# Performance work log

Measured on AMD Instinct MI355X. Metric: run time of the kernel, lower is better.

The kernel has to match this reference:

```python
"""Hybrid decoder trunk: DEPTH layers, each = pre-RMSNorm -> three parallel causal token mixers
(stick-breaking attention, MoBA block-sparse attention, LongNet-style dilated sliding-window attention)
fed by one combined input projection, each branch projected to D_MODEL, merged with per-channel sigmoid
gates (Griffin-style), one output projection, residual; then pre-RMSNorm -> SwiGLU FFN, residual.

Inputs:  x (BATCH, SEQ, D_MODEL) float32 plus per-layer stacked parameters (leading DEPTH axis) and one
T5 relative-position bias table (N_BUCKETS, H_B + H_C) shared by all layers.
Output:  (BATCH, SEQ, D_MODEL).
"""
import math
import jax, jax.numpy as jnp
from jax import lax

D_MODEL = 2048
BATCH = 4
SEQ = 4096
DEPTH = 2

HEAD_DIM = 128
H_A = 4
H_B = 6
H_C = 6
N_HEADS = H_A + H_B + H_C
H_SOFT = H_B + H_C
MIX_WIDTH = N_HEADS * HEAD_DIM
N_BRANCH = 3
D_FF = -(-(8 * D_MODEL) // (3 * 256)) * 256
Q_BLOCK = 128
MOBA_BLOCK = 256
MOBA_TOPK = 3
MOBA_Q_CHUNK = 32
DILATIONS = ((128, 1), (512, 4), (2048, 16))
BAND_BLOCK = 128
N_BUCKETS = 32
MAX_DISTANCE = 2048
RMS_EPS = 1e-6
NEG_INF = -1e30


def rmsnorm(x, g):
    xf = x.astype(jnp.float32)
    y = xf * lax.rsqrt(jnp.mean(xf * xf, axis=-1, keepdims=True) + RMS_EPS)
    return (y * g.astype(jnp.float32)).astype(x.dtype)


def t5_bucket(dist):
    max_exact = N_BUCKETS // 2
    d = jnp.maximum(dist, 0)
    df = jnp.maximum(d, 1).astype(jnp.float32)
    large = max_exact + (jnp.log(df / max_exact) / math.log(MAX_DISTANCE / max_exact)
                         * (N_BUCKETS - max_exact)).astype(jnp.int32)
    large = jnp.minimum(large, N_BUCKETS - 1)
    return jnp.where(d < max_exact, d, large)


def stick_breaking_attention(q, k, v):
    B, H, S, hd = q.shape
    scale = hd ** -0.5
    kpos = jnp.arange(S)

    def block(i):
        t0 = i * Q_BLOCK
        qb = lax.dynamic_slice_in_dim(q, t0, Q_BLOCK, axis=2)
        z = jnp.einsum('bhqd,bhkd->bhqk', qb, k).astype(jnp.float32) * scale
        qpos = t0 + jnp.arange(Q_BLOCK)
        past = kpos[None, :] < qpos[:, None]
        log_beta = jax.nn.log_sigmoid(z)
        log_1mb = jnp.where(past, jax.nn.log_sigmoid(-z), 0.0)
        after = lax.cumsum(log_1mb, axis=3, reverse=True) - log_1mb
        w = jnp.where(past, jnp.exp(log_beta + after), 0.0)
        return jnp.einsum('bhqk,bhkd->bhqd', w.astype(v.dtype), v)

    out = lax.map(block, jnp.arange(S // Q_BLOCK))
    return jnp.moveaxis(out, 0, 2).reshape(B, H, S, hd)


def moba_attention(q, k, v, bias_table):
    B, H, S, hd = q.shape
    nb = -(-S // MOBA_BLOCK)
    s_pad = nb * MOBA_BLOCK
    pad = ((0, 0), (0, 0), (0, s_pad - S), (0, 0))
    kp, vp = jnp.pad(k, pad), jnp.pad(v, pad)
    kblk = kp.reshape(B, H, nb, MOBA_BLOCK, hd)
    vblk = vp.reshape(B, H, nb, MOBA_BLOCK, hd)
    scale = hd ** -0.5
    bias_hb = bias_table.T.astype(jnp.float32)
    n_sel = min(MOBA_TOPK, nb - 1)
    own_blk = jnp.arange(S) // MOBA_BLOCK
    if n_sel > 0:
        kmean = jnp.mean(kblk, axis=3)
        gate = jnp.einsum('bhsd,bhnd->bhsn', q, kmean).astype(jnp.float32)
        fully_past = jnp.arange(nb)[None, :] < own_blk[:, None]
        gate = jnp.where(fully_past, gate, NEG_INF)
        _, sel = lax.top_k(gate, n_sel)
        sel_ok = sel < own_blk[:, None]
    b_idx = jnp.arange(B)[:, None, None, None]
    h_idx = jnp.arange(H)[None, :, None, None]
    in_blk = jnp.arange(MOBA_BLOCK)

    def chunk(i):
        t0 = i * MOBA_Q_CHUNK
        qc = lax.dynamic_slice_in_dim(q, t0, MOBA_Q_CHUNK, axis=2)
        tq = t0 + jnp.arange(MOBA_Q_CHUNK)
        b0 = (t0 // MOBA_BLOCK) * MOBA_BLOCK
        k_own = lax.dynamic_slice_in_dim(kp, b0, MOBA_BLOCK, axis=2)
        v_own = lax.dynamic_slice_in_dim(vp, b0, MOBA_BLOCK, axis=2)
        dist = tq[:, None] - (b0 + in_blk)[None, :]
        l_own = jnp.einsum('bhqd,bhkd->bhqk', qc, k_own).astype(jnp.float32) * scale
        l_own = jnp.where(dist >= 0, l_own + bias_hb[:, t5_bucket(dist)], NEG_INF)
        if n_sel == 0:
            p = jax.nn.softmax(l_own, axis=-1).astype(v.dtype)
            return jnp.einsum('bhqk,bhkd->bhqd', p, v_own)
        sc = lax.dynamic_slice_in_dim(sel, t0, MOBA_Q_CHUNK, axis=2)
        ok = lax.dynamic_slice_in_dim(sel_ok, t0, MOBA_Q_CHUNK, axis=2)
        k_sel = kblk[b_idx, h_idx, sc]
        v_sel = vblk[b_idx, h_idx, sc]
        dist_sel = tq[:, None, None] - (sc[..., None] * MOBA_BLOCK + in_blk)
        l_sel = jnp.einsum('bhqd,bhqnkd->bhqnk', qc, k_sel).astype(jnp.float32) * scale
        l_sel = l_sel + bias_hb[h_idx[..., None], t5_bucket(dist_sel)]
        n_past = n_sel * MOBA_BLOCK
        l_sel = jnp.where(ok[..., None], l_sel, NEG_INF).reshape(B, H, MOBA_Q_CHUNK, n_past)
        p = jax.nn.softmax(jnp.concatenate([l_sel, l_own], axis=-1), axis=-1).astype(v.dtype)
        o = jnp.einsum('bhqk,bhqkd->bhqd', p[..., :n_past],
                       v_sel.reshape(B, H, MOBA_Q_CHUNK, n_past, hd))
        return o + jnp.einsum('bhqk,bhkd->bhqd', p[..., n_past:], v_own)

    out = lax.map(chunk, jnp.arange(S // MOBA_Q_CHUNK))
    return jnp.moveaxis(out, 0, 2).reshape(B, H, S, hd)


def dilated_attention(q, k, v, bias_table):
    B, H, S, hd = q.shape
    scale = hd ** -0.5
    bb = BAND_BLOCK
    qi = jnp.arange(bb)[:, None]
    kj = jnp.arange(2 * bb)[None, :]
    delta = qi + bb - kj
    outs, lses = [], []
    for window, r in DILATIONS:
        span = window // r
        L = S // r
        nb = -(-L // bb)
        Lp = nb * bb

        def to_sub(t):
            t = t.reshape(B, H, L, r, hd).swapaxes(2, 3)
            return jnp.pad(t, ((0, 0), (0, 0), (0, 0), (0, Lp - L), (0, 0)))

        def band(t):
            t = jnp.pad(to_sub(t), ((0, 0), (0, 0), (0, 0), (bb, 0), (0, 0))).reshape(B, H, r, nb + 1, bb, hd)
            return jnp.concatenate([t[:, :, :, :-1], t[:, :, :, 1:]], axis=4)

        qs = to_sub(q).reshape(B, H, r, nb, bb, hd)
        kb, vb = band(k), band(v)
        key_idx = (jnp.arange(nb)[:, None, None] - 1) * bb + kj[None]
        mask = (delta >= 0) & (delta <= span) & (key_idx >= 0)
        bias = jnp.transpose(bias_table[t5_bucket(delta * r)], (2, 0, 1)).astype(jnp.float32)
        logits = jnp.einsum('bhrnqd,bhrnkd->bhrnqk', qs, kb).astype(jnp.float32) * scale
        logits = jnp.where(mask, logits + bias[:, None, None], NEG_INF)
        m = jnp.max(logits, axis=-1, keepdims=True)
        p = jnp.exp(logits - m)
        den = jnp.sum(p, axis=-1, keepdims=True)
        o = jnp.einsum('bhrnqk,bhrnkd->bhrnqd', (p / den).astype(v.dtype), vb)
        lse = (m + jnp.log(den))[..., 0]

        def from_sub(t):
            t = t.reshape((B, H, r, Lp) + t.shape[5:])[:, :, :, :L]
            return jnp.swapaxes(t, 2, 3).reshape((B, H, S) + t.shape[4:])

        outs.append(from_sub(o))
        lses.append(from_sub(lse))
    w = jax.nn.softmax(jnp.stack(lses, axis=0), axis=0)
    return jnp.einsum('gbhs,gbhsd->bhsd', w.astype(v.dtype), jnp.stack(outs, axis=0))


def hybrid_layer(x, g_mix, w_in, q_gain, k_gain, w_branch, w_out, g_ffn, w_gu, w_down, rel_bias):
    B, S, _ = x.shape
    h = rmsnorm(x, g_mix)
    proj = h @ w_in
    qkv = proj[..., :3 * MIX_WIDTH].reshape(B, S, 3, N_HEADS, HEAD_DIM)
    qkv = jnp.transpose(qkv, (2, 0, 3, 1, 4))
    q, k, v = qkv[0], qkv[1], qkv[2]
    gates = jax.nn.sigmoid(proj[..., 3 * MIX_WIDTH:].astype(jnp.float32)).astype(x.dtype)
    gates = gates.reshape(B, S, N_BRANCH, D_MODEL)

    o_a = stick_breaking_attention(q[:, :H_A], k[:, :H_A], v[:, :H_A])
    qn = rmsnorm(q[:, H_A:], q_gain[:, None, :])
    kn = rmsnorm(k[:, H_A:], k_gain[:, None, :])
    o_b = moba_attention(qn[:, :H_B], kn[:, :H_B], v[:, H_A:H_A + H_B], rel_bias[:, :H_B])
    o_c = dilated_attention(qn[:, H_B:], kn[:, H_B:], v[:, H_A + H_B:], rel_bias[:, H_B:])

    def flat(o):
        return jnp.transpose(o, (0, 2, 1, 3)).reshape(B, S, -1)

    ea, eb = H_A * HEAD_DIM, (H_A + H_B) * HEAD_DIM
    merged = (gates[:, :, 0] * (flat(o_a) @ w_branch[:ea])
              + gates[:, :, 1] * (flat(o_b) @ w_branch[ea:eb])
              + gates[:, :, 2] * (flat(o_c) @ w_branch[eb:]))
    x = x + merged @ w_out

    h2 = rmsnorm(x, g_ffn)
    gu = h2 @ w_gu
    x = x + (jax.nn.silu(gu[..., :D_FF]) * gu[..., D_FF:]) @ w_down
    return x


def setup_inputs(seed: int = 0) -> dict:
    key = jax.random.key(seed)
    ks = jax.random.split(key, 11)

    def nrm(k, shape, s):
        return jax.random.normal(k, shape, jnp.float32) * s

    return {
        'x': nrm(ks[0], (BATCH, SEQ, D_MODEL), 1.0),
        'g_mix': 1.0 + nrm(ks[1], (DEPTH, D_MODEL), 0.02),
        'w_in': nrm(ks[2], (DEPTH, D_MODEL, 3 * MIX_WIDTH + N_BRANCH * D_MODEL), D_MODEL ** -0.5),
        'q_gain': 1.0 + nrm(ks[3], (DEPTH, H_SOFT, HEAD_DIM), 0.02),
        'k_gain': 1.0 + nrm(ks[4], (DEPTH, H_SOFT, HEAD_DIM), 0.02),
        'w_branch': nrm(ks[5], (DEPTH, MIX_WIDTH, D_MODEL), (MIX_WIDTH / N_BRANCH) ** -0.5),
        'w_out': nrm(ks[6], (DEPTH, D_MODEL, D_MODEL), D_MODEL ** -0.5),
        'g_ffn': 1.0 + nrm(ks[7], (DEPTH, D_MODEL), 0.02),
        'w_gu': nrm(ks[8], (DEPTH, D_MODEL, 2 * D_FF), D_MODEL ** -0.5),
        'w_down': nrm(ks[9], (DEPTH, D_FF, D_MODEL), D_FF ** -0.5),
        'rel_bias': nrm(ks[10], (N_BUCKETS, H_SOFT), 0.5),
    }


def reference(x, g_mix, w_in, q_gain, k_gain, w_branch, w_out, g_ffn, w_gu, w_down, rel_bias):
    for l in range(DEPTH):
        x = hybrid_layer(x, g_mix[l], w_in[l], q_gain[l], k_gain[l], w_branch[l], w_out[l],
                         g_ffn[l], w_gu[l], w_down[l], rel_bias)
    return x
```

## Files before the change

### kernel.hip

```cpp
#include <hip/hip_runtime.h>
#include <hip/hip_cooperative_groups.h>
#include <cstdio>
#include <cstdint>
namespace cg = cooperative_groups;

#ifndef MK_DUP_PRO
#define MK_DUP_PRO 1
#define MK_DUP_BIG 1
#define MK_DUP_BR 1
#define MK_DUP_ATT 1
#define MK_DUP_SYNC 1
#endif
#ifndef MK_PH_END
#define MK_PH_END 15
#endif
#ifndef MK_COOP
#define MK_COOP 1
#endif

namespace pg8 {
#define PG8_LAS __attribute__((address_space(3)))
typedef unsigned short bf16_t;
typedef short bf16x8 __attribute__((ext_vector_type(8)));
typedef float f32x4 __attribute__((ext_vector_type(4)));
typedef unsigned u32x4 __attribute__((ext_vector_type(4)));
typedef unsigned u32x2 __attribute__((ext_vector_type(2)));
constexpr int BM = 256, BK = 64, HALF = 128, HTB = HALF * BK * 2, STAGE_BYTES = 8 * HTB, NXCD = 8, WGM = 8;

__host__ __device__ __forceinline__ int lds_byte(int r, int c) { const int st = (r >> 4) * 2 + (c >> 5), rr = r & 15, cc = c & 31, ob = rr * 64 + cc * 2; return st * 1024 + (ob ^ (((ob >> 9) & 1) << 5)); }
__host__ __device__ __forceinline__ void stage_rc(int b, int& R, int& C) { const int st = b / 1024, sb = b % 1024, swz = sb ^ (((sb >> 9) & 1) << 5); R = (st >> 1) * 16 + swz / 64; C = (st & 1) * 32 + (swz % 64) / 2; }
__host__ __device__ __forceinline__ int perm32(int rho) { const int n = rho >> 4, i = rho & 15; return 8 * (i >> 2) + 4 * n + (i & 3); }

struct Unit { int pm, pn; };
struct Gemm { const bf16_t* A; const bf16_t* Bt; int lda, ldb, M, N, K; };

struct StaticOrder {
    int nM, nN, nwg, G, c;
    __host__ __device__ void init(int M, int N, int G_, int c_) { nM = M / BM; nN = N / BM; nwg = nM * nN; G = G_; c = c_; }
    __host__ __device__ bool next(int i, Unit& u) const {
        const int L = i * G + c; if (L >= nwg) return false;
        int wgid = L; { const int q = nwg / NXCD, r = nwg % NXCD, xcd = wgid % NXCD, off = wgid / NXCD; wgid = (xcd < r ? xcd * (q + 1) : r * (q + 1) + (xcd - r) * q) + off; }
        const int nig = WGM * nN, gid = wgid / nig, fm = gid * WGM, gsz = (nM - fm) < WGM ? (nM - fm) : WGM;
        u.pm = fm + ((wgid % nig) % gsz); u.pn = (wgid % nig) / gsz; return true;
    }
};

typedef float f32x2c_t __attribute__((ext_vector_type(2))); typedef __bf16 bf16x2c_t __attribute__((ext_vector_type(2)));
__device__ __forceinline__ unsigned cvt_pk_bf16(float lo, float hi) { f32x2c_t v = {lo, hi}; bf16x2c_t b = __builtin_convertvector(v, bf16x2c_t); return __builtin_bit_cast(unsigned, b); }
__device__ __forceinline__ float bf_lo(unsigned w) { return __uint_as_float(w << 16); }
__device__ __forceinline__ float bf_hi(unsigned w) { return __uint_as_float(w & 0xffff0000u); }
__device__ __forceinline__ float sigmoidf_(float v) { return __builtin_amdgcn_rcpf(1.0f + __builtin_amdgcn_exp2f(v * -1.4426950408889634f)); }


struct EpiIn {
    static constexpr bool PERM = true;
    bf16_t* qkv; bf16_t* gates; const float* ss; const float* qg; const float* kg; float* kmean; PG8_LAS unsigned char* xl;
    __device__ __forceinline__ void operator()(const f32x4 (&acc)[2][2][4][2], const Unit& u, int wr, int wc, int fr, int fq) const {
        const int row0 = u.pm * BM + wr * 64 + fr; const bool isg = u.pn >= 24;
        bf16_t* base = isg ? gates : qkv; const int col0 = (isg ? u.pn - 24 : u.pn) * BM + wc * 32 + 8 * fq;
        float rsv[2][4];
#pragma unroll
        for (int ai = 0; ai < 2; ++ai)
#pragma unroll
            for (int m = 0; m < 4; ++m) rsv[ai][m] = ss[row0 + ai * HALF + m * 16];
#pragma unroll
        for (int ai = 0; ai < 2; ++ai)
#pragma unroll
            for (int m = 0; m < 4; ++m) rsv[ai][m] = rsqrtf(rsv[ai][m] * (1.0f / 2048.0f) + 1e-6f);
        const int sec = u.pn >> 3, hp = u.pn & 7; const bool soft = (u.pn < 16) && (hp >= 2);
        if (!soft) {
#pragma unroll
            for (int ai = 0; ai < 2; ++ai)
#pragma unroll
                for (int m = 0; m < 4; ++m) { const int row = row0 + ai * HALF + m * 16; const float rs = rsv[ai][m];
                    bf16_t* rowp = base + (size_t)row * 6144 + col0;
#pragma unroll
                    for (int bj = 0; bj < 2; ++bj) { f32x4 v0 = acc[ai][bj][m][0] * rs, v1 = acc[ai][bj][m][1] * rs;
                        if (isg) { v0 = (f32x4){sigmoidf_(v0[0]), sigmoidf_(v0[1]), sigmoidf_(v0[2]), sigmoidf_(v0[3])}; v1 = (f32x4){sigmoidf_(v1[0]), sigmoidf_(v1[1]), sigmoidf_(v1[2]), sigmoidf_(v1[3])}; }
                        u32x4 w; w.x = cvt_pk_bf16(v0[0], v0[1]); w.y = cvt_pk_bf16(v0[2], v0[3]); w.z = cvt_pk_bf16(v1[0], v1[1]); w.w = cvt_pk_bf16(v1[2], v1[3]);
                        *(u32x4*)(rowp + bj * HALF) = w; } }
            return;
        }
        PG8_LAS float* part = (PG8_LAS float*)xl; PG8_LAS float* colsum = (PG8_LAS float*)(xl + 8192);
#pragma unroll
        for (int ai = 0; ai < 2; ++ai)
#pragma unroll
            for (int m = 0; m < 4; ++m)
#pragma unroll
                for (int bj = 0; bj < 2; ++bj) { const f32x4 a0 = acc[ai][bj][m][0] * rsv[ai][m], a1 = acc[ai][bj][m][1] * rsv[ai][m];
                    float s = (a0[0] * a0[0] + a0[1] * a0[1]) + (a0[2] * a0[2] + a0[3] * a0[3]) + (a1[0] * a1[0] + a1[1] * a1[1]) + (a1[2] * a1[2] + a1[3] * a1[3]);
                    s += __shfl_xor(s, 16); s += __shfl_xor(s, 32);
                    if (fq == 0) part[((ai * HALF + wr * 64 + m * 16 + fr) * 2 + bj) * 4 + wc] = s; }
        asm volatile("s_waitcnt lgkmcnt(0)" ::: "memory"); __builtin_amdgcn_s_barrier(); asm volatile("" ::: "memory");
        const bool km = (sec == 1) && (hp <= 4);
        const float* gbase = (sec ? kg : qg) + (2 * hp - 4) * 128 + wc * 32 + 8 * fq;
        float gn[2][8], cs[2][8];
#pragma unroll
        for (int bj = 0; bj < 2; ++bj)
#pragma unroll
            for (int e = 0; e < 8; ++e) { gn[bj][e] = gbase[bj * 128 + e]; cs[bj][e] = 0.f; }
#pragma unroll
        for (int ai = 0; ai < 2; ++ai)
#pragma unroll
            for (int m = 0; m < 4; ++m) { const int rl = ai * HALF + wr * 64 + m * 16 + fr; bf16_t* rowp = base + (size_t)(u.pm * BM + rl) * 6144 + col0;
#pragma unroll
                for (int bj = 0; bj < 2; ++bj) { const f32x4 p = *(const PG8_LAS f32x4*)(part + (rl * 2 + bj) * 4);
                    const float sc = rsv[ai][m] * rsqrtf(((p[0] + p[1]) + (p[2] + p[3])) * (1.0f / 128.0f) + 1e-6f);
                    float r[8];
#pragma unroll
                    for (int e = 0; e < 4; ++e) { r[e] = acc[ai][bj][m][0][e] * sc * gn[bj][e]; r[4 + e] = acc[ai][bj][m][1][e] * sc * gn[bj][4 + e]; }
#pragma unroll
                    for (int e = 0; e < 8; ++e) cs[bj][e] += r[e];
                    u32x4 w; w.x = cvt_pk_bf16(r[0], r[1]); w.y = cvt_pk_bf16(r[2], r[3]); w.z = cvt_pk_bf16(r[4], r[5]); w.w = cvt_pk_bf16(r[6], r[7]);
                    *(u32x4*)(rowp + bj * HALF) = w; } }
        if (km) {
#pragma unroll
            for (int bj = 0; bj < 2; ++bj)
#pragma unroll
                for (int e = 0; e < 8; ++e) { float c = cs[bj][e]; c += __shfl_xor(c, 1); c += __shfl_xor(c, 2); c += __shfl_xor(c, 4); c += __shfl_xor(c, 8);
                    if (fr == 0) colsum[wr * 256 + bj * 128 + wc * 32 + 8 * fq + e] = c; }
            asm volatile("s_waitcnt lgkmcnt(0)" ::: "memory"); __builtin_amdgcn_s_barrier(); asm volatile("" ::: "memory");
            if (wr == 0) { const int c = wc * 64 + fq * 16 + fr;
                const int hs = 2 * hp - 4 + (c >> 7);
                kmean[((size_t)((u.pm >> 4) * 6 + hs) * 16 + (u.pm & 15)) * 128 + (c & 127)] = (colsum[c] + colsum[256 + c]) * (1.0f / 256.0f); }
        }
    }
};
struct EpiGU {
    static constexpr bool PERM = true;
    bf16_t* act; const float* ss;
    __device__ __forceinline__ void operator()(const f32x4 (&acc)[2][2][4][2], const Unit& u, int wr, int wc, int fr, int fq) const {
        const int row0 = u.pm * BM + wr * 64 + fr; const int col0 = u.pn * HALF + wc * 32 + 8 * fq;
        float ssv[2][4];
#pragma unroll
        for (int ai = 0; ai < 2; ++ai)
#pragma unroll
            for (int m = 0; m < 4; ++m) ssv[ai][m] = ss[row0 + ai * HALF + m * 16];
#pragma unroll
        for (int ai = 0; ai < 2; ++ai)
#pragma unroll
            for (int m = 0; m < 4; ++m) { const int row = row0 + ai * HALF + m * 16; const float rs = rsqrtf(ssv[ai][m] * (1.0f / 2048.0f) + 1e-6f);
                float r[8];
#pragma unroll
                for (int n = 0; n < 2; ++n)
#pragma unroll
                    for (int e = 0; e < 4; ++e) { const float g = acc[ai][0][m][n][e] * rs, up = acc[ai][1][m][n][e] * rs; r[n * 4 + e] = g * sigmoidf_(g) * up; }
                u32x4 w; w.x = cvt_pk_bf16(r[0], r[1]); w.y = cvt_pk_bf16(r[2], r[3]); w.z = cvt_pk_bf16(r[4], r[5]); w.w = cvt_pk_bf16(r[6], r[7]);
                *(u32x4*)(act + (size_t)row * 5632 + col0) = w; }
    }
};
struct EpiBranch {
    static constexpr bool PERM = true;
    bf16_t* merged; const bf16_t* gates; int gcol; int first;
    __device__ __forceinline__ void operator()(const f32x4 (&acc)[2][2][4][2], const Unit& u, int wr, int wc, int fr, int fq) const {
        const int row0 = u.pm * BM + wr * 64 + fr; const int col0 = u.pn * BM + wc * 32 + 8 * fq;
#pragma unroll
        for (int aq = 0; aq < 4; ++aq) { const int ai = aq >> 1, m0 = 2 * (aq & 1);
            u32x4 gw[2][2], pw[2][2];
#pragma unroll
            for (int mm = 0; mm < 2; ++mm)
#pragma unroll
                for (int bj = 0; bj < 2; ++bj) { const int row = row0 + ai * HALF + (m0 + mm) * 16, col = col0 + bj * HALF;
                    gw[mm][bj] = *(const u32x4*)(gates + (size_t)row * 6144 + gcol + col);
                    pw[mm][bj] = first ? (u32x4){0u, 0u, 0u, 0u} : *(const u32x4*)(merged + (size_t)row * 6144 + col); }
#pragma unroll
            for (int mm = 0; mm < 2; ++mm)
#pragma unroll
                for (int bj = 0; bj < 2; ++bj) { const int m = m0 + mm; const int row = row0 + ai * HALF + m * 16, col = col0 + bj * HALF;
                    const u32x4 g_ = gw[mm][bj], p_ = pw[mm][bj]; float r[8];
                    r[0] = bf_lo(g_.x) * acc[ai][bj][m][0][0] + bf_lo(p_.x); r[1] = bf_hi(g_.x) * acc[ai][bj][m][0][1] + bf_hi(p_.x);
                    r[2] = bf_lo(g_.y) * acc[ai][bj][m][0][2] + bf_lo(p_.y); r[3] = bf_hi(g_.y) * acc[ai][bj][m][0][3] + bf_hi(p_.y);
                    r[4] = bf_lo(g_.z) * acc[ai][bj][m][1][0] + bf_lo(p_.z); r[5] = bf_hi(g_.z) * acc[ai][bj][m][1][1] + bf_hi(p_.z);
                    r[6] = bf_lo(g_.w) * acc[ai][bj][m][1][2] + bf_lo(p_.w); r[7] = bf_hi(g_.w) * acc[ai][bj][m][1][3] + bf_hi(p_.w);
                    u32x4 w; w.x = cvt_pk_bf16(r[0], r[1]); w.y = cvt_pk_bf16(r[2], r[3]); w.z = cvt_pk_bf16(r[4], r[5]); w.w = cvt_pk_bf16(r[6], r[7]);
                    *(u32x4*)(merged + (size_t)row * 6144 + col) = w; }
            asm volatile("" ::: "memory");
        }
    }
};
struct EpiResid {
    static constexpr bool PERM = true;
    const float* basef; const bf16_t* baseb; float* out; bf16_t* xb; float* ss;
    __device__ __forceinline__ void operator()(const f32x4 (&acc)[2][2][4][2], const Unit& u, int wr, int wc, int fr, int fq) const {
        const int row0 = u.pm * BM + wr * 64 + fr; const int col0 = u.pn * BM + wc * 32 + 8 * fq;
#pragma unroll
        for (int aq = 0; aq < 4; ++aq) { const int ai = aq >> 1, m0 = 2 * (aq & 1);
            f32x4 bv[2][2][2];
            if (basef) {
#pragma unroll
                for (int mm = 0; mm < 2; ++mm)
#pragma unroll
                    for (int bj = 0; bj < 2; ++bj) { const size_t off = (size_t)(row0 + ai * HALF + (m0 + mm) * 16) * 2048 + col0 + bj * HALF;
                        bv[mm][bj][0] = *(const f32x4*)(basef + off); bv[mm][bj][1] = *(const f32x4*)(basef + off + 4); }
            } else {
                u32x4 bw[2][2];
#pragma unroll
                for (int mm = 0; mm < 2; ++mm)
#pragma unroll
                    for (int bj = 0; bj < 2; ++bj) bw[mm][bj] = *(const u32x4*)(baseb + (size_t)(row0 + ai * HALF + (m0 + mm) * 16) * 2048 + col0 + bj * HALF);
#pragma unroll
                for (int mm = 0; mm < 2; ++mm)
#pragma unroll
                    for (int bj = 0; bj < 2; ++bj) { const u32x4 w_ = bw[mm][bj];
                        bv[mm][bj][0] = (f32x4){bf_lo(w_.x), bf_hi(w_.x), bf_lo(w_.y), bf_hi(w_.y)}; bv[mm][bj][1] = (f32x4){bf_lo(w_.z), bf_hi(w_.z), bf_lo(w_.w), bf_hi(w_.w)}; }
            }
#pragma unroll
            for (int mm = 0; mm < 2; ++mm) { const int m = m0 + mm; const int row = row0 + ai * HALF + m * 16; float sq = 0.f;
#pragma unroll
                for (int bj = 0; bj < 2; ++bj) { const size_t off = (size_t)row * 2048 + col0 + bj * HALF;
                    const f32x4 o0 = bv[mm][bj][0] + acc[ai][bj][m][0], o1 = bv[mm][bj][1] + acc[ai][bj][m][1];
                    if (out) { *(f32x4*)(out + off) = o0; *(f32x4*)(out + off + 4) = o1; }
                    sq += (o0[0] * o0[0] + o0[1] * o0[1]) + (o0[2] * o0[2] + o0[3] * o0[3]) + (o1[0] * o1[0] + o1[1] * o1[1]) + (o1[2] * o1[2] + o1[3] * o1[3]);
                    if (xb) { u32x4 w; w.x = cvt_pk_bf16(o0[0], o0[1]); w.y = cvt_pk_bf16(o0[2], o0[3]); w.z = cvt_pk_bf16(o1[0], o1[1]); w.w = cvt_pk_bf16(o1[2], o1[3]); *(u32x4*)(xb + off) = w; } }
                if (ss) { sq += __shfl_xor(sq, 16); sq += __shfl_xor(sq, 32); if (fq == 0) atomicAdd(ss + row, sq); } }
            asm volatile("" ::: "memory");
        }
    }
};

template <class Epi, class Sched>
__device__ __forceinline__ void gemm_phase(PG8_LAS unsigned char* lds, const Gemm g, const Sched& S, const Epi& E, const int tid) {
    const int wid = __builtin_amdgcn_readfirstlane(tid >> 6), lane = tid & 63, wr = wid >> 2, wc = wid & 3, fr = lane & 15, fq = lane >> 4;
    const int nt = g.K / BK;
    unsigned voffA[2], voffB[2];
#pragma unroll
    for (int i = 0; i < 2; ++i) { int R, C; stage_rc(tid * 16 + i * 8192, R, C); const int Rb = Epi::PERM ? ((R & ~31) + perm32(R & 31)) : R;
        voffA[i] = (unsigned)(R * g.lda + C) * 2u; voffB[i] = (unsigned)(Rb * g.ldb + C) * 2u; }
    const size_t kstep = (size_t)(BK * 2);
    const size_t hstepA = (size_t)HALF * g.lda * 2, hstepB = (size_t)HALF * g.ldb * 2;
    const size_t tstepA = 2 * hstepA, tstepB = 2 * hstepB;
    const unsigned ldsw = (unsigned)wid * 1024u;
    const int aoff = lds_byte(wr * 64 + fr, fq * 8), boff = lds_byte(wc * 32 + fr, fq * 8);
#define PG8_SA(b, h) (((b) * 2 + (h)) * HTB)
#define PG8_SB(b, h) ((4 + (b) * 2 + (h)) * HTB)
#define PG8_STAGE(bufoff, gbase, voff) do { _Pragma("unroll") for (int _i = 0; _i < 2; ++_i) \
        __builtin_amdgcn_global_load_lds((const unsigned*)((const char*)(gbase) + (voff)[_i]), (PG8_LAS unsigned*)(lds + (bufoff) + ldsw + _i * 8192), 16, 0, 0); } while (0)
#define PG8_LDA(dst, b, h) do { _Pragma("unroll") for (int m = 0; m < 4; ++m) _Pragma("unroll") for (int k = 0; k < 2; ++k) dst[m][k] = *(const PG8_LAS bf16x8*)(lds + PG8_SA(b, h) + aoff + m * 2048 + k * 1024); } while (0)
#define PG8_LDB(dst, b, h) do { _Pragma("unroll") for (int n = 0; n < 2; ++n) _Pragma("unroll") for (int k = 0; k < 2; ++k) dst[n][k] = *(const PG8_LAS bf16x8*)(lds + PG8_SB(b, h) + boff + n * 2048 + k * 1024); } while (0)
#define PG8_MMA(ai, bj, At, Bt) do { __builtin_amdgcn_s_setprio(1); _Pragma("unroll") for (int m = 0; m < 4; ++m) _Pragma("unroll") for (int n = 0; n < 2; ++n) _Pragma("unroll") for (int k = 0; k < 2; ++k) \
        acc[ai][bj][m][n] = __builtin_amdgcn_mfma_f32_16x16x32_bf16(Bt[n][k], At[m][k], acc[ai][bj][m][n], 0, 0, 0); __builtin_amdgcn_s_setprio(0); } while (0)
#define PG8_WAIT_V(n) asm volatile("s_waitcnt vmcnt(" #n ")" ::: "memory")
#define PG8_WAIT_L(n) asm volatile("s_waitcnt lgkmcnt(" #n ")" ::: "memory")
#define PG8_BAR __builtin_amdgcn_s_barrier()
#define PG8_SCHED __builtin_amdgcn_sched_barrier(0)
    Unit cur, nxt; int ui = 0;
    if (!S.next(0, cur)) return;
    f32x4 acc[2][2][4][2];
#pragma unroll
    for (int a = 0; a < 2; ++a)
#pragma unroll
        for (int b = 0; b < 2; ++b)
#pragma unroll
            for (int m = 0; m < 4; ++m)
#pragma unroll
                for (int n = 0; n < 2; ++n) acc[a][b][m][n] = (f32x4){0.f, 0.f, 0.f, 0.f};
    bf16x8 At[4][2], B0[2][2], B1[2][2];
    const char* cA = (const char*)g.A + (size_t)cur.pm * tstepA; const char* cB = (const char*)g.Bt + (size_t)cur.pn * tstepB;
    PG8_STAGE(PG8_SB(0, 0), cB, voffB); PG8_STAGE(PG8_SB(0, 1), cB + hstepB, voffB); PG8_STAGE(PG8_SA(0, 0), cA, voffA); PG8_STAGE(PG8_SA(0, 1), cA + hstepA, voffA);
    if (wr == 1) PG8_BAR;
    PG8_WAIT_V(2); PG8_BAR;
    PG8_STAGE(PG8_SB(1, 0), cB + kstep, voffB); PG8_STAGE(PG8_SA(1, 0), cA + kstep, voffA); PG8_STAGE(PG8_SB(1, 1), cB + hstepB + kstep, voffB);
    PG8_WAIT_V(6); PG8_BAR;
    for (;;) {
        const bool has_next = S.next(ui + 1, nxt);
        const char* nA = has_next ? (const char*)g.A + (size_t)nxt.pm * tstepA : cA; const char* nB = has_next ? (const char*)g.Bt + (size_t)nxt.pn * tstepB : cB;
        for (int t = 0; t < nt; t += 2) {
            const bool last = (t == nt - 2);
            const char* a1 = cA + (size_t)(t + 1) * kstep;
            const char* a2 = last ? nA : cA + (size_t)(t + 2) * kstep; const char* b2 = last ? nB : cB + (size_t)(t + 2) * kstep;
            const char* a3 = a2 + kstep; const char* b3 = b2 + kstep;
            PG8_LDB(B0, 0, 0); PG8_LDB(B1, 0, 1); PG8_SCHED; PG8_LDA(At, 0, 0); PG8_STAGE(PG8_SA(1, 1), a1 + hstepA, voffA);
            PG8_WAIT_V(8); PG8_WAIT_L(0); PG8_BAR; PG8_MMA(0, 0, At, B0); PG8_MMA(0, 1, At, B1); PG8_BAR; PG8_SCHED;
            PG8_LDA(At, 0, 1); PG8_STAGE(PG8_SB(0, 0), b2, voffB); PG8_STAGE(PG8_SB(0, 1), b2 + hstepB, voffB); PG8_STAGE(PG8_SA(0, 0), a2, voffA);
            PG8_WAIT_V(8); PG8_WAIT_L(0); PG8_BAR; PG8_MMA(1, 0, At, B0); PG8_MMA(1, 1, At, B1); PG8_BAR; PG8_SCHED;
            PG8_LDB(B0, 1, 0); PG8_LDB(B1, 1, 1); PG8_SCHED; PG8_LDA(At, 1, 0); PG8_STAGE(PG8_SA(0, 1), a2 + hstepA, voffA);
            PG8_WAIT_V(8); PG8_WAIT_L(0); PG8_BAR; PG8_MMA(0, 0, At, B0); PG8_MMA(0, 1, At, B1); PG8_BAR; PG8_SCHED;
            PG8_LDA(At, 1, 1); PG8_STAGE(PG8_SB(1, 0), b3, voffB); PG8_STAGE(PG8_SB(1, 1), b3 + hstepB, voffB); PG8_STAGE(PG8_SA(1, 0), a3, voffA);
            PG8_WAIT_V(8); PG8_WAIT_L(0); PG8_BAR; PG8_MMA(1, 0, At, B0); PG8_MMA(1, 1, At, B1); PG8_BAR; PG8_SCHED;
        }
        if (wr == 0) PG8_BAR;
        E(acc, cur, wr, wc, fr, fq);
        if (!has_next) break;
#pragma unroll
        for (int a = 0; a < 2; ++a)
#pragma unroll
            for (int b = 0; b < 2; ++b)
#pragma unroll
                for (int m = 0; m < 4; ++m)
#pragma unroll
                    for (int n = 0; n < 2; ++n) acc[a][b][m][n] = (f32x4){0.f, 0.f, 0.f, 0.f};
        cur = nxt; cA = nA; cB = nB; ++ui;
        if (wr == 1) PG8_BAR;
    }
    PG8_WAIT_V(0);
    PG8_BAR;
#undef PG8_SA
#undef PG8_SB
#undef PG8_STAGE
#undef PG8_LDA
#undef PG8_LDB
#undef PG8_MMA
#undef PG8_WAIT_V
#undef PG8_WAIT_L
#undef PG8_BAR
#undef PG8_SCHED
}
}

#define GAS __attribute__((address_space(1)))
#define LAS __attribute__((address_space(3)))
typedef unsigned short bf16_t;
typedef short bf16x8 __attribute__((ext_vector_type(8)));
typedef short s16x4 __attribute__((ext_vector_type(4)));
typedef float f32x4 __attribute__((ext_vector_type(4)));
typedef float f32x16 __attribute__((ext_vector_type(16)));
typedef unsigned u32x4 __attribute__((ext_vector_type(4)));
typedef unsigned u32x2 __attribute__((ext_vector_type(2)));

constexpr int DM = 2048, BATCH = 4, SEQ = 4096, M = BATCH * SEQ, DFF = 5632, NIN = 12288, NGU = 11264, QKVP = 6144;
constexpr int NWAVES = 8, NTHR = 512;
constexpr size_t MiB = 1u << 20;
constexpr size_t WS_CTR = 0, WS_SS = 64 * 1024, WS_LUT = 512 * 1024, WS_KM = 1 * MiB;
constexpr size_t WS_WIN = 4 * MiB, WS_WBR = 100 * MiB, WS_WOUT = 116 * MiB, WS_WGU = 132 * MiB, WS_WDN = 220 * MiB;
constexpr size_t WS_XB = 264 * MiB, WS_QKV = 328 * MiB, WS_GATES = 520 * MiB, WS_END = 712 * MiB;
constexpr int LDS_BYTES = 143360;
constexpr int ATT_V_OFF = 0, ATT_LUT_OFF = 65536, ATT_KM_OFF = 81920, DIL_K_OFF = 73728, MISC_OFF = 142336;

struct Args {
    const float* x; const float* g_mix; const float* w_in; const float* q_gain; const float* k_gain; const float* w_branch; const float* w_out;
    const float* g_ffn; const float* w_gu; const float* w_down; const float* rel_bias;
    float* out; unsigned char* ws; int ph_lo, ph_hi;
};

__device__ __forceinline__ unsigned f2bf(float f) { unsigned u = __builtin_bit_cast(unsigned, f); return (u + 0x7fffu + ((u >> 16) & 1u)) >> 16; }
__device__ __forceinline__ unsigned pk2(float lo, float hi) { return pg8::cvt_pk_bf16(lo, hi); }
__device__ __forceinline__ float wave_sum(float v) {
#pragma unroll
    for (int o = 1; o < 64; o <<= 1) v += __shfl_xor(v, o);
    return v;
}

template <bool GU>
__device__ __forceinline__ void transpose_item(const float* W, const float* gk, int K, int N, bf16_t* WT, LAS float* scr, int item, int lane) {
    const int nblk = N / 32, kb = item / nblk, nb = item % nblk, k0 = 64 * kb, n0 = 32 * nb;
    float v[32];
#pragma unroll
    for (int i = 0; i < 32; ++i) v[i] = W[(size_t)(k0 + 2 * i + (lane >> 5)) * N + n0 + (lane & 31)];
#pragma unroll
    for (int i = 0; i < 32; ++i) { const int kk = 2 * i + (lane >> 5); if (gk) v[i] *= gk[k0 + kk]; scr[kk * 33 + (lane & 31)] = v[i]; }
    asm volatile("s_waitcnt lgkmcnt(0)" ::: "memory");
    const int c = lane & 7;
#pragma unroll
    for (int j = 0; j < 4; ++j) { const int n = (lane >> 3) + 8 * j; const LAS float* s = scr + (8 * c) * 33 + n;
        u32x4 o; o.x = pk2(s[0 * 33], s[1 * 33]); o.y = pk2(s[2 * 33], s[3 * 33]); o.z = pk2(s[4 * 33], s[5 * 33]); o.w = pk2(s[6 * 33], s[7 * 33]);
        int col = n0 + n, drow;
        if (GU) { const int half = col >= DFF ? 1 : 0, jj = col - half * DFF; drow = 256 * (jj >> 7) + 128 * half + (jj & 127); } else drow = col;
        *(u32x4*)(WT + (size_t)drow * K + k0 + 8 * c) = o; }
    asm volatile("s_waitcnt lgkmcnt(0)" ::: "memory");
}

__device__ __forceinline__ void phase_prologue(const Args& a, LAS unsigned char* lds, int tid, int lane, int wave) {
    unsigned char* ws = a.ws;
    LAS float* scr = (LAS float*)(lds + wave * 16384);
    int NGW = gridDim.x * NWAVES; asm volatile("" : "+s"(NGW));
    const int gw = blockIdx.x * NWAVES + wave;
// ... 383 lines not shown
            gp[i] = __shfl_xor(g[i], 32); }
        float sg[4]; sg[3] = 0.f; sg[2] = g[3] + gp[3]; sg[1] = sg[2] + g[2] + gp[2]; sg[0] = sg[1] + g[1] + gp[1];
        const float tot = sg[0] + g[0] + gp[0];
#pragma unroll
        for (int i = 0; i < 4; ++i) { const float basei = sg[i] + R + (h == 0 ? gp[i] : 0.f);
            float suf = 0.f;
#pragma unroll
            for (int j = 3; j >= 0; --j) { const int r = 4 * i + j; const int kap = 8 * i + 4 * h + j; const bool past = kap < dbase;
                const float l1 = past ? (lb[r] - sacc[r] * SCALE) : 0.f;
                lb[r] = past ? __expf(lb[r] + suf + basei) : 0.f; suf += l1; } }
        R += tot;
        bf16x8 P0, P1; pack_p(lb, P0, P1);
        pv(o, vl, P0, P1, lane);
        if (!more || __all(R < -110.0f)) break;
        --kt;
    }
    store_o(o, 1.0f, Ob + (size_t)(b * SEQ + t) * OP + ha * 128, lane);
}

__device__ __forceinline__ void phase_attention(const Args& a, int l, int rep, LAS unsigned char* lds, int tid, int lane, int wave) {
    unsigned* ctr0 = (unsigned*)(a.ws + WS_CTR) + (l + 2 * rep) * 64;
    bf16_t* Ob = l == 0 ? (bf16_t*)a.out : (bf16_t*)(a.ws + WS_QKV); const int OP = l == 0 ? DM : QKVP;
    volatile LAS unsigned* misc = (volatile LAS unsigned*)(lds + MISC_OFF);
    int xq = (int)((unsigned)__builtin_amdgcn_s_getreg((3 << 11) | 20) & 7u), left = 8;
    for (;;) {
        __syncthreads();
        if (tid == 0) misc[0] = atomicAdd(ctr0 + xq * 8, 1u);
        __syncthreads();
        const int j = (int)misc[0];
        if (j >= 128) { if (--left == 0) break; xq = (xq + 1) & 7; continue; }
        if (j < 48) { const int qb = 15 - j / 3, bh = 3 * xq + j % 3; unit_moba(a, l, Ob, OP, bh / 6, bh % 6, qb, lds, tid, lane, wave); }
        else if (j < 96) { const int jj = j - 48, qb = jj % 16, bh = 3 * xq + jj / 16; unit_dilated(a, l, Ob, OP, bh / 6, bh % 6, qb, lds, tid, lane, wave); }
        else { const int jj = j - 96, qb = 15 - jj / 2, bh = 2 * xq + jj % 2; unit_sb(a, Ob, OP, bh / 4, bh % 4, qb, lds, tid, lane, wave); }
    }
}
}

__device__ __forceinline__ void grid_barrier(unsigned* bar, unsigned k) {
    asm volatile("s_waitcnt vmcnt(0) lgkmcnt(0)" ::: "memory");
    __syncthreads();
    if (threadIdx.x == 0) {
        const unsigned G = gridDim.x, g = blockIdx.x & 7u, nloc = (G - g + 7u) >> 3, ngrp = G < 8u ? G : 8u;
        __builtin_amdgcn_fence(__ATOMIC_RELEASE, "agent");
        asm volatile("s_waitcnt vmcnt(0)" ::: "memory");
        const unsigned old = __hip_atomic_fetch_add(bar + 64 * g, 1u, __ATOMIC_RELAXED, __HIP_MEMORY_SCOPE_AGENT);
        if (old + 1u == nloc * k) __hip_atomic_fetch_add(bar + 512, 1u, __ATOMIC_RELAXED, __HIP_MEMORY_SCOPE_AGENT);
        unsigned spins = 0;
        while (__hip_atomic_load(bar + 512, __ATOMIC_RELAXED, __HIP_MEMORY_SCOPE_AGENT) < ngrp * k) { __builtin_amdgcn_s_sleep(2); if (++spins > (1u << 24)) break; }
        __builtin_amdgcn_fence(__ATOMIC_ACQUIRE, "agent");
        asm volatile("s_waitcnt vmcnt(0)" ::: "memory");
    }
    __syncthreads();
}

__global__ void __launch_bounds__(NTHR, 2) hybrid_fwd(Args a_) {
    __shared__ __attribute__((aligned(16))) unsigned char lds_raw[LDS_BYTES];
    LAS unsigned char* lds = (LAS unsigned char*)lds_raw;
    const int ph_lo = a_.ph_lo, ph_hi = a_.ph_hi;
    int n_grid = 0;
    for (int ph = ph_lo; ph < ph_hi; ++ph) {
        {
        constexpr int rep = 0;
        int tid = threadIdx.x; asm volatile("" : "+v"(tid));
        const int lane = tid & 63, wave = __builtin_amdgcn_readfirstlane(tid >> 6);
        const __attribute__((address_space(4))) Args* ap = (const __attribute__((address_space(4))) Args*)__builtin_amdgcn_kernarg_segment_ptr(); asm volatile("" : "+s"(ap));
        Args a; a.x = ap->x; a.g_mix = ap->g_mix; a.w_in = ap->w_in; a.q_gain = ap->q_gain; a.k_gain = ap->k_gain; a.w_branch = ap->w_branch; a.w_out = ap->w_out;
        a.g_ffn = ap->g_ffn; a.w_gu = ap->w_gu; a.w_down = ap->w_down; a.rel_bias = ap->rel_bias; a.out = ap->out; a.ws = ap->ws; a.ph_lo = 0; a.ph_hi = 0;
        unsigned char* ws = a.ws;
        const int G = gridDim.x, cidx = blockIdx.x;
        float* ss = (float*)(ws + WS_SS);
        bf16_t* xb = (bf16_t*)(ws + WS_XB); bf16_t* qkv = (bf16_t*)(ws + WS_QKV); bf16_t* gates = (bf16_t*)(ws + WS_GATES);
        bf16_t* ob = qkv; bf16_t* merged = qkv + 2048; bf16_t* act = qkv;
        if (ph == 0) phase_prologue(a, lds, tid, lane, wave);
        else {
            const int l = (ph - 1) / 7, k = (ph - 1) % 7;
            if (k == 0) {
                pg8::Gemm g{xb, (const bf16_t*)(ws + WS_WIN) + (size_t)l * NIN * DM, DM, DM, M, NIN, DM}; pg8::StaticOrder S; S.init(M, NIN, G, cidx);
                pg8::EpiIn E{qkv, gates, ss + (size_t)(2 * l) * M, a.q_gain + (size_t)l * 12 * 128, a.k_gain + (size_t)l * 12 * 128, (float*)(ws + WS_KM), lds + 132096};
                pg8::gemm_phase<pg8::EpiIn, pg8::StaticOrder>(lds, g, S, E, tid);
            } else if (k == 1) {   }
            else if (k == 2) att::phase_attention(a, l, rep, lds, tid, lane, wave);
            else if (k == 3) {
                const bf16_t* wbt = (const bf16_t*)(ws + WS_WBR) + (size_t)l * DM * DM;
                for (int br = 0; br < 3; ++br) {
                    const int k0 = br == 0 ? 0 : (br == 1 ? 512 : 1280), kl = br == 0 ? 512 : 768;
                    pg8::Gemm g{(l == 0 ? (const bf16_t*)a.out : ob) + k0, wbt + k0, l == 0 ? DM : QKVP, DM, M, DM, kl}; pg8::StaticOrder S; S.init(M, DM, G, cidx);
                    pg8::EpiBranch E{merged, gates, br * 2048, br == 0 ? 1 : 0};
                    pg8::gemm_phase<pg8::EpiBranch, pg8::StaticOrder>(lds, g, S, E, tid);
                }
            } else if (k == 4 || k == 6) {
                const bool dn = (k == 6);
                pg8::Gemm g{dn ? act : merged, dn ? (const bf16_t*)(ws + WS_WDN) + (size_t)l * DM * DFF : (const bf16_t*)(ws + WS_WOUT) + (size_t)l * DM * DM,
                            dn ? DFF : QKVP, dn ? DFF : DM, M, DM, dn ? DFF : DM};
                pg8::StaticOrder S; S.init(M, DM, G, cidx);
                const bool first = (l == 0 && !dn), lastp = dn && (l == 1);
                pg8::EpiResid E{first ? a.x : nullptr, first ? nullptr : xb, lastp ? a.out : nullptr, lastp ? nullptr : xb, lastp ? nullptr : ss + (size_t)(2 * l + (dn ? 2 : 1)) * M};
                pg8::gemm_phase<pg8::EpiResid, pg8::StaticOrder>(lds, g, S, E, tid);
            } else {
                pg8::Gemm g{xb, (const bf16_t*)(ws + WS_WGU) + (size_t)l * NGU * DM, DM, DM, M, NGU, DM}; pg8::StaticOrder S; S.init(M, NGU, G, cidx);
                pg8::EpiGU E{act, ss + (size_t)(2 * l + 1) * M};
                pg8::gemm_phase<pg8::EpiGU, pg8::StaticOrder>(lds, g, S, E, tid);
            }
        }
        }
        if (ph + 1 < ph_hi) {
            if (ph == ph_lo) cg::this_grid().sync();
            else if ((ph - 1) % 7 != 0) { ++n_grid; grid_barrier((unsigned*)(a_.ws + WS_CTR) + 256, (unsigned)n_grid); }
        }
    }
}

__global__ void fill_const(float* o, int n, float v) { for (int i = blockIdx.x * blockDim.x + threadIdx.x; i < n; i += gridDim.x * blockDim.x) o[i] = v; }
extern "C" void kernel_launch(void* const* d_in, const int* in_sizes, int n_in, void* d_out, int out_size, void* d_ws, size_t ws_size, hipStream_t stream) {
    static int grid = 0;
    if (grid == 0) {
        if (n_in != 11 || in_sizes[0] != M * DM || out_size != M * DM || ws_size < WS_END) { fprintf(stderr, "kernel_launch: unexpected shapes / workspace (n_in %d, ws %zu); nothing launched\n", n_in, ws_size); grid = -1; return; }
        int dev = 0, cus = 0, per_cu = 0;
        if (hipGetDevice(&dev) != hipSuccess || hipDeviceGetAttribute(&cus, hipDeviceAttributeMultiprocessorCount, dev) != hipSuccess || cus < 1) cus = 256;
        if (hipOccupancyMaxActiveBlocksPerMultiprocessor(&per_cu, hybrid_fwd, NTHR, 0) != hipSuccess || per_cu < 1) per_cu = 1;
        (void)hipGetLastError();
        grid = cus * per_cu;
    }
    if (grid < 0) return;
    Args a{};
    a.x = (const float*)d_in[0]; a.g_mix = (const float*)d_in[1]; a.w_in = (const float*)d_in[2]; a.q_gain = (const float*)d_in[3]; a.k_gain = (const float*)d_in[4];
    a.w_branch = (const float*)d_in[5]; a.w_out = (const float*)d_in[6]; a.g_ffn = (const float*)d_in[7]; a.w_gu = (const float*)d_in[8]; a.w_down = (const float*)d_in[9];
    a.rel_bias = (const float*)d_in[10]; a.out = (float*)d_out; a.ws = (unsigned char*)d_ws;
#if MK_COOP
    a.ph_lo = 0; a.ph_hi = MK_PH_END;
    void* args[] = {&a};
    hipError_t e = hipLaunchCooperativeKernel((void*)hybrid_fwd, dim3(grid), dim3(NTHR), args, 0, stream);
    if (e != hipSuccess) fprintf(stderr, "kernel_launch: cooperative launch failed: %s (grid %d)\n", hipGetErrorString(e), grid);
#else
    for (int ph = 0; ph < MK_PH_END; ++ph) { a.ph_lo = ph; a.ph_hi = ph + 1; hipLaunchKernelGGL(hybrid_fwd, dim3(grid), dim3(NTHR), 0, stream, a); }
#endif
}
```

Baseline: 4.961 ms.

## Fuse three branch GEMMs into one K-segmented pass with in-register gate rescaling

The three per-branch projection GEMMs ran as separate passes, and each pass read and wrote the merged bf16 buffer. They now run in a single scheduled pass that iterates over K segments per output tile and keeps the accumulators in registers between segments. Between segments the accumulator is rescaled by the ratio gate_prev/gate_next, and the final epilogue multiplies by the last gate. This removes two round trips of merged-buffer traffic and two tile-startup phases. The risk is numerical: the code divides by gates clamped at 1e-30, and the extra reciprocal and gate loads add epilogue work.

```diff
diff --git a/kernel.hip b/kernel.hip
--- a/kernel.hip
+++ b/kernel.hip
@@ -31,7 +31,7 @@
 __host__ __device__ __forceinline__ void stage_rc(int b, int& R, int& C) { const int st = b / 1024, sb = b % 1024, swz = sb ^ (((sb >> 9) & 1) << 5); R = (st >> 1) * 16 + swz / 64; C = (st & 1) * 32 + (swz % 64) / 2; }
 __host__ __device__ __forceinline__ int perm32(int rho) { const int n = rho >> 4, i = rho & 15; return 8 * (i >> 2) + 4 * n + (i & 3); }
 
-struct Unit { int pm, pn; };
+struct Unit { int pm, pn, seg; };
 struct Gemm { const bf16_t* A; const bf16_t* Bt; int lda, ldb, M, N, K; };
 
 struct StaticOrder {
@@ -41,8 +41,18 @@
         const int L = i * G + c; if (L >= nwg) return false;
         int wgid = L; { const int q = nwg / NXCD, r = nwg % NXCD, xcd = wgid % NXCD, off = wgid / NXCD; wgid = (xcd < r ? xcd * (q + 1) : r * (q + 1) + (xcd - r) * q) + off; }
         const int nig = WGM * nN, gid = wgid / nig, fm = gid * WGM, gsz = (nM - fm) < WGM ? (nM - fm) : WGM;
-        u.pm = fm + ((wgid % nig) % gsz); u.pn = (wgid % nig) / gsz; return true;
-    }
+        u.pm = fm + ((wgid % nig) % gsz); u.pn = (wgid % nig) / gsz; u.seg = 0; return true;
+    }
+    __device__ __forceinline__ int koff(const Unit&) const { return 0; }
+    __device__ __forceinline__ int nt(const Unit&, int K) const { return K / BK; }
+    __device__ __forceinline__ bool keep_acc(const Unit&) const { return false; }
+};
+struct BranchOrder {
+    StaticOrder so;
+    __device__ __forceinline__ bool next(int i, Unit& u) const { if (!so.next(i / 3, u)) return false; u.seg = i % 3; return true; }
+    __device__ __forceinline__ int koff(const Unit& u) const { return u.seg == 0 ? 0 : (u.seg == 1 ? 512 : 1280); }
+    __device__ __forceinline__ int nt(const Unit& u, int) const { return u.seg == 0 ? 8 : 12; }
+    __device__ __forceinline__ bool keep_acc(const Unit& u) const { return u.seg < 2; }
 };
 
 typedef float f32x2c_t __attribute__((ext_vector_type(2))); typedef __bf16 bf16x2c_t __attribute__((ext_vector_type(2)));
@@ -151,28 +161,44 @@
 };
 struct EpiBranch {
     static constexpr bool PERM = true;
-    bf16_t* merged; const bf16_t* gates; int gcol; int first;
-    __device__ __forceinline__ void operator()(const f32x4 (&acc)[2][2][4][2], const Unit& u, int wr, int wc, int fr, int fq) const {
+    bf16_t* merged; const bf16_t* gates;
+    __device__ __forceinline__ void rescale(f32x4 (&acc)[2][2][4][2], const Unit& u, int wr, int wc, int fr, int fq, int from) const {
+        int row0 = u.pm * BM + wr * 64 + fr; asm volatile("" : "+v"(row0));
+        const int col0 = u.pn * BM + wc * 32 + 8 * fq + from * 2048; const float nlo = from ? 1e-30f : 0.f;
+#pragma unroll
+        for (int ai = 0; ai < 2; ++ai)
+#pragma unroll
+            for (int m = 0; m < 4; ++m) {
+#pragma unroll
+                for (int bj = 0; bj < 2; ++bj) { const unsigned off_ = (unsigned)((row0 + ai * HALF + m * 16) * 6144 + col0 + bj * HALF) * 2u;
+                    const u32x4 a_ = *(const u32x4*)((const char*)gates + off_), b_ = *(const u32x4*)((const char*)gates + off_ + 4096u);
+                    f32x4 r0, r1;
+                    r0[0] = fmaxf(bf_lo(a_.x), nlo) * __builtin_amdgcn_rcpf(fmaxf(bf_lo(b_.x), 1e-30f)); r0[1] = fmaxf(bf_hi(a_.x), nlo) * __builtin_amdgcn_rcpf(fmaxf(bf_hi(b_.x), 1e-30f));
+                    r0[2] = fmaxf(bf_lo(a_.y), nlo) * __builtin_amdgcn_rcpf(fmaxf(bf_lo(b_.y), 1e-30f)); r0[3] = fmaxf(bf_hi(a_.y), nlo) * __builtin_amdgcn_rcpf(fmaxf(bf_hi(b_.y), 1e-30f));
+                    r1[0] = fmaxf(bf_lo(a_.z), nlo) * __builtin_amdgcn_rcpf(fmaxf(bf_lo(b_.z), 1e-30f)); r1[1] = fmaxf(bf_hi(a_.z), nlo) * __builtin_amdgcn_rcpf(fmaxf(bf_hi(b_.z), 1e-30f));
+                    r1[2] = fmaxf(bf_lo(a_.w), nlo) * __builtin_amdgcn_rcpf(fmaxf(bf_lo(b_.w), 1e-30f)); r1[3] = fmaxf(bf_hi(a_.w), nlo) * __builtin_amdgcn_rcpf(fmaxf(bf_hi(b_.w), 1e-30f));
+                    acc[ai][bj][m][0] = acc[ai][bj][m][0] * r0; acc[ai][bj][m][1] = acc[ai][bj][m][1] * r1; }
+                asm volatile("" ::: "memory");
+            }
+    }
+    __device__ __forceinline__ void operator()(f32x4 (&acc)[2][2][4][2], const Unit& u, int wr, int wc, int fr, int fq) const {
+        if (u.seg < 2) { rescale(acc, u, wr, wc, fr, fq, u.seg); return; }
         const int row0 = u.pm * BM + wr * 64 + fr; const int col0 = u.pn * BM + wc * 32 + 8 * fq;
 #pragma unroll
         for (int aq = 0; aq < 4; ++aq) { const int ai = aq >> 1, m0 = 2 * (aq & 1);
-            u32x4 gw[2][2], pw[2][2];
+            u32x4 gw[2][2];
 #pragma unroll
             for (int mm = 0; mm < 2; ++mm)
 #pragma unroll
-                for (int bj = 0; bj < 2; ++bj) { const int row = row0 + ai * HALF + (m0 + mm) * 16, col = col0 + bj * HALF;
-                    gw[mm][bj] = *(const u32x4*)(gates + (size_t)row * 6144 + gcol + col);
-                    pw[mm][bj] = first ? (u32x4){0u, 0u, 0u, 0u} : *(const u32x4*)(merged + (size_t)row * 6144 + col); }
+                for (int bj = 0; bj < 2; ++bj) gw[mm][bj] = *(const u32x4*)(gates + (size_t)(row0 + ai * HALF + (m0 + mm) * 16) * 6144 + 4096 + col0 + bj * HALF);
 #pragma unroll
             for (int mm = 0; mm < 2; ++mm)
 #pragma unroll
-                for (int bj = 0; bj < 2; ++bj) { const int m = m0 + mm; const int row = row0 + ai * HALF + m * 16, col = col0 + bj * HALF;
-                    const u32x4 g_ = gw[mm][bj], p_ = pw[mm][bj]; float r[8];
-                    r[0] = bf_lo(g_.x) * acc[ai][bj][m][0][0] + bf_lo(p_.x); r[1] = bf_hi(g_.x) * acc[ai][bj][m][0][1] + bf_hi(p_.x);
-                    r[2] = bf_lo(g_.y) * acc[ai][bj][m][0][2] + bf_lo(p_.y); r[3] = bf_hi(g_.y) * acc[ai][bj][m][0][3] + bf_hi(p_.y);
-                    r[4] = bf_lo(g_.z) * acc[ai][bj][m][1][0] + bf_lo(p_.z); r[5] = bf_hi(g_.z) * acc[ai][bj][m][1][1] + bf_hi(p_.z);
-                    r[6] = bf_lo(g_.w) * acc[ai][bj][m][1][2] + bf_lo(p_.w); r[7] = bf_hi(g_.w) * acc[ai][bj][m][1][3] + bf_hi(p_.w);
-                    u32x4 w; w.x = cvt_pk_bf16(r[0], r[1]); w.y = cvt_pk_bf16(r[2], r[3]); w.z = cvt_pk_bf16(r[4], r[5]); w.w = cvt_pk_bf16(r[6], r[7]);
+                for (int bj = 0; bj < 2; ++bj) { const int m = m0 + mm; const int row = row0 + ai * HALF + m * 16, col = col0 + bj * HALF; const u32x4 g_ = gw[mm][bj];
+                    const float c0 = fmaxf(bf_lo(g_.x), 1e-30f), c1 = fmaxf(bf_hi(g_.x), 1e-30f), c2 = fmaxf(bf_lo(g_.y), 1e-30f), c3 = fmaxf(bf_hi(g_.y), 1e-30f);
+                    const float c4 = fmaxf(bf_lo(g_.z), 1e-30f), c5 = fmaxf(bf_hi(g_.z), 1e-30f), c6 = fmaxf(bf_lo(g_.w), 1e-30f), c7 = fmaxf(bf_hi(g_.w), 1e-30f);
+                    u32x4 w; w.x = cvt_pk_bf16(acc[ai][bj][m][0][0] * c0, acc[ai][bj][m][0][1] * c1); w.y = cvt_pk_bf16(acc[ai][bj][m][0][2] * c2, acc[ai][bj][m][0][3] * c3);
+                    w.z = cvt_pk_bf16(acc[ai][bj][m][1][0] * c4, acc[ai][bj][m][1][1] * c5); w.w = cvt_pk_bf16(acc[ai][bj][m][1][2] * c6, acc[ai][bj][m][1][3] * c7);
                     *(u32x4*)(merged + (size_t)row * 6144 + col) = w; }
             asm volatile("" ::: "memory");
         }
@@ -221,7 +247,6 @@
 template <class Epi, class Sched>
 __device__ __forceinline__ void gemm_phase(PG8_LAS unsigned char* lds, const Gemm g, const Sched& S, const Epi& E, const int tid) {
     const int wid = __builtin_amdgcn_readfirstlane(tid >> 6), lane = tid & 63, wr = wid >> 2, wc = wid & 3, fr = lane & 15, fq = lane >> 4;
-    const int nt = g.K / BK;
     unsigned voffA[2], voffB[2];
 #pragma unroll
     for (int i = 0; i < 2; ++i) { int R, C; stage_rc(tid * 16 + i * 8192, R, C); const int Rb = Epi::PERM ? ((R & ~31) + perm32(R & 31)) : R;
@@ -255,7 +280,7 @@
 #pragma unroll
                 for (int n = 0; n < 2; ++n) acc[a][b][m][n] = (f32x4){0.f, 0.f, 0.f, 0.f};
     bf16x8 At[4][2], B0[2][2], B1[2][2];
-    const char* cA = (const char*)g.A + (size_t)cur.pm * tstepA; const char* cB = (const char*)g.Bt + (size_t)cur.pn * tstepB;
+    const char* cA = (const char*)g.A + (size_t)cur.pm * tstepA + 2 * S.koff(cur); const char* cB = (const char*)g.Bt + (size_t)cur.pn * tstepB + 2 * S.koff(cur);
     PG8_STAGE(PG8_SB(0, 0), cB, voffB); PG8_STAGE(PG8_SB(0, 1), cB + hstepB, voffB); PG8_STAGE(PG8_SA(0, 0), cA, voffA); PG8_STAGE(PG8_SA(0, 1), cA + hstepA, voffA);
     if (wr == 1) PG8_BAR;
     PG8_WAIT_V(2); PG8_BAR;
@@ -263,7 +288,8 @@
     PG8_WAIT_V(6); PG8_BAR;
     for (;;) {
         const bool has_next = S.next(ui + 1, nxt);
-        const char* nA = has_next ? (const char*)g.A + (size_t)nxt.pm * tstepA : cA; const char* nB = has_next ? (const char*)g.Bt + (size_t)nxt.pn * tstepB : cB;
+        const char* nA = has_next ? (const char*)g.A + (size_t)nxt.pm * tstepA + 2 * S.koff(nxt) : cA; const char* nB = has_next ? (const char*)g.Bt + (size_t)nxt.pn * tstepB + 2 * S.koff(nxt) : cB;
+        const int nt = S.nt(cur, g.K);
         for (int t = 0; t < nt; t += 2) {
             const bool last = (t == nt - 2);
             const char* a1 = cA + (size_t)(t + 1) * kstep;
@@ -281,6 +307,7 @@
         if (wr == 0) PG8_BAR;
         E(acc, cur, wr, wc, fr, fq);
         if (!has_next) break;
+        if (!S.keep_acc(cur))
 #pragma unroll
         for (int a = 0; a < 2; ++a)
 #pragma unroll
@@ -830,12 +857,9 @@
             else if (k == 2) att::phase_attention(a, l, rep, lds, tid, lane, wave);
             else if (k == 3) {
                 const bf16_t* wbt = (const bf16_t*)(ws + WS_WBR) + (size_t)l * DM * DM;
-                for (int br = 0; br < 3; ++br) {
-                    const int k0 = br == 0 ? 0 : (br == 1 ? 512 : 1280), kl = br == 0 ? 512 : 768;
-                    pg8::Gemm g{(l == 0 ? (const bf16_t*)a.out : ob) + k0, wbt + k0, l == 0 ? DM : QKVP, DM, M, DM, kl}; pg8::StaticOrder S; S.init(M, DM, G, cidx);
-                    pg8::EpiBranch E{merged, gates, br * 2048, br == 0 ? 1 : 0};
-                    pg8::gemm_phase<pg8::EpiBranch, pg8::StaticOrder>(lds, g, S, E, tid);
-                }
+                pg8::Gemm g{(l == 0 ? (const bf16_t*)a.out : ob), wbt, l == 0 ? DM : QKVP, DM, M, DM, DM}; pg8::BranchOrder S; S.so.init(M, DM, G, cidx);
+                pg8::EpiBranch E{merged, gates};
+                pg8::gemm_phase<pg8::EpiBranch, pg8::BranchOrder>(lds, g, S, E, tid);
             } else if (k == 4 || k == 6) {
                 const bool dn = (k == 6);
                 pg8::Gemm g{dn ? act : merged, dn ? (const bf16_t*)(ws + WS_WDN) + (size_t)l * DM * DFF : (const bf16_t*)(ws + WS_WOUT) + (size_t)l * DM * DM,
```

New measurement: 4.876 ms. Within noise of the previous version (-1.7%).
